# Optimization experiments

Measured on AMD Instinct MI355X. Metric: run time of the kernel, lower is better.

Reference implementation:

```python
import jax, jax.numpy as jnp
from jax import lax
import numpy as np

D_MODEL = 2048
BATCH = 2
SEQ = 4096
DEPTH = 2

GRID_W = 64
CTX_LEN = 256
BRANCH = 1024
N_BRANCH = 3
EPS = 1e-6

RW_HEADS = 16
RW_HD = 64
RW_LORA = 64
RW_GN_EPS = 64e-5
RW_SHIFT = 3 * BRANCH + 4 * RW_LORA

AT_HEADS = 8
AT_KV = 2
AT_HD = 128
Q_BLOCK = 128
ROPE_THETA = 10000.0

ML_HEADS = 4
ML_DK = 128
ML_DV = 256
ML_CHUNK = 128
GATE_CAP = 15.0

IN_SIZES = (RW_SHIFT, BRANCH,
            AT_HEADS * AT_HD, AT_KV * AT_HD, AT_KV * AT_HD, BRANCH,
            ML_HEADS * ML_DK, ML_HEADS * ML_DK, ML_HEADS * ML_DV, BRANCH, 4 * ML_HEADS, BRANCH,
            N_BRANCH * D_MODEL)
D_IN = sum(IN_SIZES)


def rms_norm(x, g):
    xf = x.astype(jnp.float32)
    y = xf * lax.rsqrt(jnp.mean(xf * xf, axis=-1, keepdims=True) + EPS)
    return (y * g.astype(jnp.float32)).astype(x.dtype)


def segment_neighbours(u, n_ctx):
    L = u.shape[1]
    pos = jnp.arange(L)
    zero = jnp.zeros((), u.dtype)
    prev = jnp.pad(u[:, :-1], ((0, 0), (1, 0), (0, 0)))
    nxt = jnp.pad(u[:, 1:], ((0, 0), (0, 1), (0, 0)))
    prev = jnp.where((pos == n_ctx)[None, :, None], zero, prev)
    nxt = jnp.where((pos == n_ctx - 1)[None, :, None], zero, nxt)
    return prev, nxt


def axial_rope(x, cos, sin):
    shp = x.shape
    q = AT_HD // 4
    xs = x.reshape(*shp[:-1], 2, 2, q)
    x1, x2 = xs[..., 0, :], xs[..., 1, :]
    expand = (1,) * (x.ndim - 3)
    c = cos.reshape(cos.shape[0], *expand, 2, q).astype(x.dtype)
    s = sin.reshape(sin.shape[0], *expand, 2, q).astype(x.dtype)
    return jnp.stack([x1 * c - x2 * s, x1 * s + x2 * c], axis=-2).reshape(shp)


def rwkv7_scan(r, w, a, b, k, v):
    Bsz, L, H, N = r.shape

    def step(S, inp):
        r_t, w_t, a_t, b_t, k_t, v_t = inp
        sa = jnp.einsum('bhvk,bhk->bhv', S, a_t)
        S = S * w_t[:, :, None, :] + sa[..., None] * b_t[:, :, None, :] + v_t[..., None] * k_t[:, :, None, :]
        return S, jnp.einsum('bhvk,bhk->bhv', S, r_t)

    S0 = jnp.zeros((Bsz, H, N, N), jnp.float32)
    xs = tuple(jnp.swapaxes(t, 0, 1) for t in (r, w, a, b, k, v))
    _, y = lax.scan(step, S0, xs)
    return jnp.swapaxes(y, 0, 1)


def rwkv7_branch(xr, xk, xv, xwd, xad, w_up, w0, a_up, a0, k_k, k_a, r_k, ln_w, ln_b, bwd):
    f32 = jnp.float32
    Bsz, L, _ = xr.shape
    heads = lambda t: t.astype(f32).reshape(Bsz, L, RW_HEADS, RW_HD)
    r, k, v = heads(xr), heads(xk), heads(xv)
    kk = k * k_k.astype(f32).reshape(RW_HEADS, RW_HD)
    kk = kk / jnp.maximum(jnp.linalg.norm(kk, axis=-1, keepdims=True), 1e-12)
    k_a = k_a.astype(f32).reshape(RW_HEADS, RW_HD)
    outs = []
    for d, order in ((0, None), (1, bwd)):
        wd = xwd[..., d * RW_LORA:(d + 1) * RW_LORA].astype(f32)
        ad = xad[..., d * RW_LORA:(d + 1) * RW_LORA].astype(f32)
        w_log = -jax.nn.softplus(-(w0[d].astype(f32) + jnp.tanh(wd) @ w_up[d].astype(f32))) - 0.5
        decay = heads(jnp.exp(-jnp.exp(w_log)))
        a = heads(jax.nn.sigmoid(a0[d].astype(f32) + ad @ a_up[d].astype(f32)))
        kd = k * (1.0 + (a - 1.0) * k_a)
        seqs = (r, decay, -kk, kk * a, kd, v)
        if order is not None:
            seqs = tuple(jnp.take(t, order, axis=1) for t in seqs)
        y_d = rwkv7_scan(*seqs)
        if order is not None:
            y_d = jnp.take(y_d, order, axis=1)
        outs.append(y_d)
    y = outs[0] + outs[1]
    mu = jnp.mean(y, axis=-1, keepdims=True)
    var = jnp.mean(jnp.square(y - mu), axis=-1, keepdims=True)
    y = (y - mu) * lax.rsqrt(var + RW_GN_EPS) * ln_w.astype(f32).reshape(RW_HEADS, RW_HD) \
        + ln_b.astype(f32).reshape(RW_HEADS, RW_HD)
    bonus = jnp.sum(r * k * r_k.astype(f32), axis=-1, keepdims=True) * v
    return (y + bonus).reshape(Bsz, L, BRANCH)


def gqa_branch(q, k, v, q_g, k_g, cos, sin, n_ctx):
    Bsz, L, _ = q.shape
    grp = AT_HEADS // AT_KV
    q = rms_norm(q.reshape(Bsz, L, AT_KV, grp, AT_HD), q_g)
    k = rms_norm(k.reshape(Bsz, L, AT_KV, AT_HD), k_g)
    v = v.reshape(Bsz, L, AT_KV, AT_HD)
    q = axial_rope(q, cos, sin) * (AT_HD ** -0.5)
    k = axial_rope(k, cos, sin)

    def attend(qb, keys, vals):
        s = jnp.einsum('bqgrd,bkgd->bgrqk', qb, keys).astype(jnp.float32)
        p = jax.nn.softmax(s, axis=-1).astype(vals.dtype)
        return jnp.einsum('bgrqk,bkgd->bqgrd', p, vals)

    out_c = attend(q[:, :n_ctx], k[:, :n_ctx], v[:, :n_ctx]).reshape(Bsz, n_ctx, BRANCH)
    n_lat = L - n_ctx
    nb = n_lat // Q_BLOCK
    ql = q[:, n_ctx:].reshape(Bsz, nb, Q_BLOCK, AT_KV, grp, AT_HD)
    ql = jnp.moveaxis(ql, 1, 0)
    out_l = lax.map(lambda blk: attend(blk, k, v), ql)
    out_l = jnp.moveaxis(out_l, 0, 1).reshape(Bsz, n_lat, BRANCH)
    return jnp.concatenate([out_c, out_l], axis=1)


def mlstm_chunk_scan(q, k, v, logi, logf):
    Bsz, H, L, _ = q.shape
    nc = L // ML_CHUNK
    chunks = lambda t: jnp.moveaxis(t.reshape(Bsz, H, nc, ML_CHUNK, *t.shape[3:]), 2, 0)
    tri = jnp.tril(jnp.ones((ML_CHUNK, ML_CHUNK), bool))

    def step(carry, inp):
        C, n, m = carry
        qc, kc, vc, li, lf = inp
        b = jnp.cumsum(lf, axis=-1)
        g = b[..., -1]
        dmat = jnp.where(tri, b[..., :, None] - b[..., None, :] + li[..., None, :], -jnp.inf)
        m_inter = b + m[..., None]
        m_t = jnp.maximum(m_inter, jnp.max(dmat, axis=-1))
        w_inter = jnp.exp(m_inter - m_t)
        s = jnp.einsum('bhtd,bhsd->bhts', qc, kc) * jnp.exp(dmat - m_t[..., None])
        num = w_inter[..., None] * jnp.einsum('bhtd,bhdv->bhtv', qc, C) + jnp.einsum('bhts,bhsv->bhtv', s, vc)
        den = w_inter * jnp.einsum('bhtd,bhd->bht', qc, n) + jnp.sum(s, axis=-1)
        h = num / jnp.maximum(jnp.abs(den), jnp.exp(-m_t))[..., None]
        loga = g[..., None] - b + li
        m_new = jnp.maximum(g + m, jnp.max(loga, axis=-1))
        carry_scale = jnp.exp(g + m - m_new)
        wa = jnp.exp(loga - m_new[..., None])
        C = carry_scale[..., None, None] * C + jnp.einsum('bhs,bhsd,bhsv->bhdv', wa, kc, vc)
        n = carry_scale[..., None] * n + jnp.einsum('bhs,bhsd->bhd', wa, kc)
        return (C, n, m_new), h

    init = (jnp.zeros((Bsz, H, ML_DK, ML_DV), jnp.float32),
            jnp.zeros((Bsz, H, ML_DK), jnp.float32),
            jnp.zeros((Bsz, H), jnp.float32))
    _, h = lax.scan(step, init, tuple(chunks(t) for t in (q, k, v, logi, logf)))
    return jnp.moveaxis(h, 0, 2).reshape(Bsz, H, L, ML_DV)


def mlstm_branch(q, k, v, o, gate_pre, gate_b, norm_g, bwd):
    f32 = jnp.float32
    Bsz, L, _ = q.shape
    to_heads = lambda t, dh: jnp.swapaxes(t.astype(f32).reshape(Bsz, L, ML_HEADS, dh), 1, 2)
    q = to_heads(q, ML_DK) * (ML_DK ** -0.5)
    k = to_heads(k, ML_DK)
    v = to_heads(v, ML_DV)
    pre = gate_pre.astype(f32).reshape(Bsz, L, 4, ML_HEADS) + gate_b.astype(f32)
    pre = GATE_CAP * jnp.tanh(pre / GATE_CAP)
    pre = jnp.transpose(pre, (0, 2, 3, 1))
    logi = pre[:, 0:2]
    logf = jax.nn.log_sigmoid(pre[:, 2:4])
    h_f = mlstm_chunk_scan(q, k, v, logi[:, 0], logf[:, 0])
    flip = lambda t: jnp.take(t, bwd, axis=2)
    h_b = flip(mlstm_chunk_scan(flip(q), flip(k), flip(v), flip(logi[:, 1]), flip(logf[:, 1])))
    h = jnp.swapaxes(h_f + h_b, 1, 2)
    h = rms_norm(h, norm_g.reshape(ML_HEADS, ML_DV)).reshape(Bsz, L, BRANCH)
    return jax.nn.sigmoid(o.astype(f32)) * h


def hybrid_layer(z, mod_c, mod_l, norm_g, w_in, shift_mu, rw_w_up, rw_w0, rw_a_up, rw_a0,
                 rw_k_k, rw_k_a, rw_r_k, rw_ln_w, rw_ln_b, at_q_g, at_k_g, ml_gate_b, ml_norm_g,
                 w_branch, w_out, cos, sin, bwd, n_ctx):
    Bsz, L, _ = z.shape
    sh_c, sc_c, gt_c = jnp.split(mod_c, 3, axis=-1)
    sh_l, sc_l, gt_l = jnp.split(mod_l, 3, axis=-1)
    z_c, z_l = z[:, :n_ctx], z[:, n_ctx:]
    h = jnp.concatenate([rms_norm(z_c, norm_g) * (1 + sc_c) + sh_c,
                         rms_norm(z_l, norm_g) * (1 + sc_l[:, None]) + sh_l[:, None]], axis=1)
    proj = h @ w_in
    split_idx = tuple(int(i) for i in np.cumsum(IN_SIZES)[:-1])
    (rw_s, rw_g, at_q, at_k, at_v, at_g, ml_q, ml_k, ml_v, ml_o, ml_if, ml_g, merge) = \
        jnp.split(proj, split_idx, axis=-1)

    prev, nxt = segment_neighbours(rw_s, n_ctx)
    rw_s = rw_s + shift_mu[0] * (prev - rw_s) + shift_mu[1] * (nxt - rw_s)
    xr, xk, xv, xwd, xad = jnp.split(rw_s, (BRANCH, 2 * BRANCH, 3 * BRANCH, 3 * BRANCH + 2 * RW_LORA), axis=-1)
    y_a = rwkv7_branch(xr, xk, xv, xwd, xad, rw_w_up, rw_w0, rw_a_up, rw_a0, rw_k_k, rw_k_a,
                       rw_r_k, rw_ln_w, rw_ln_b, bwd).astype(z.dtype) * jax.nn.silu(rw_g)
    y_b = gqa_branch(at_q, at_k, at_v, at_q_g, at_k_g, cos, sin, n_ctx) * jax.nn.silu(at_g)
    y_c = mlstm_branch(ml_q, ml_k, ml_v, ml_o, ml_if, ml_gate_b, ml_norm_g, bwd).astype(z.dtype) * jax.nn.silu(ml_g)

    ys = jnp.stack([y_a, y_b, y_c], axis=2)
    branch = jnp.einsum('blnc,ncd->blnd', ys, w_branch)
    gates = jax.nn.sigmoid(merge).reshape(Bsz, L, N_BRANCH, D_MODEL)
    out = jnp.sum(gates * branch, axis=2) @ w_out
    return jnp.concatenate([z_c + gt_c * out[:, :n_ctx],
                            z_l + gt_l[:, None] * out[:, n_ctx:]], axis=1)


def setup_inputs(seed: int = 0) -> dict:
    key = jax.random.key(seed)
    ks = iter(jax.random.split(key, 40))
    f32 = jnp.float32
    nrm = lambda shape, s: jax.random.normal(next(ks), shape, f32) * s
    D = D_MODEL
    x = nrm((BATCH, SEQ, D), 1.0)
    c = nrm((BATCH, D), 1.0)
    ctx = nrm((BATCH, CTX_LEN, D), 1.0)
    c_ctx = nrm((D,), 1.0)
    norm_g = 1.0 + nrm((DEPTH, D), 0.02)
    w_ada = nrm((DEPTH, D, 3 * D), 0.5 * D ** -0.5)
# ... rest of the reference not shown
```

## Files before the change

### kernel.hip

```cpp
#include <hip/hip_runtime.h>
#include <hip/hip_cooperative_groups.h>
#include <cstdio>
#include <cstdint>

constexpr int D = 2048, BATCH = 2, SEQ = 4096, NCTX = 256, L = NCTX + SEQ, M = BATCH * L, DEPTH = 2;
constexpr int NIN = 17168, NP = 17152;
constexpr int BR = 1024;
constexpr int C_R = 0, C_K = 1024, C_V = 2048, C_WD = 3072, C_AD = 3200, C_RWG = 3328, C_ATQ = 4352, C_ATK = 5376, C_ATV = 5632,
              C_ATG = 5888, C_MLQ = 6912, C_MLK = 7424, C_MLV = 7936, C_MLO = 8960, C_MLG = 9984, C_MRG = 11008;
constexpr int GATE_COL = 9984;
constexpr int SIV = 9 * 64;

namespace cg = cooperative_groups;
typedef _Float16 f16;
typedef _Float16 f16x8 __attribute__((ext_vector_type(8)));
typedef _Float16 f16x4 __attribute__((ext_vector_type(4)));
typedef _Float16 f16x2 __attribute__((ext_vector_type(2)));
typedef float f32x4 __attribute__((ext_vector_type(4)));
typedef float f32x2 __attribute__((ext_vector_type(2)));
typedef unsigned u32x4 __attribute__((ext_vector_type(4)));

constexpr size_t MiB = 1u << 20;
constexpr size_t al(size_t x) { return (x + 255) / 256 * 256; }
constexpr size_t WS_CTL = 0;
constexpr size_t WS_MODV = 1 * MiB;
constexpr size_t WS_WIN = WS_MODV + al((size_t)2 * 3 * 6144 * 4);
// ... 21 lines not shown
#ifndef PROBE_PHASE
#define PROBE_PHASE 0
#endif
constexpr int NT = 512;
constexpr int LDS_BYTES = 152 * 1024;

struct Args { const float* in[25]; float* out; unsigned char* ws; int ph_lo, ph_hi; };

__device__ __forceinline__ int ltid() { int t = threadIdx.x; asm volatile("" : "+v"(t)); return t; }
__device__ __forceinline__ int lbid() { int t = blockIdx.x; asm volatile("" : "+s"(t)); return t; }
__device__ __forceinline__ float wave_sum(float v) {
#pragma unroll
  for (int o = 32; o >= 1; o >>= 1) v += __shfl_xor(v, o);
  return v;
}
__device__ __forceinline__ float wave_max(float v) {
#pragma unroll
  for (int o = 32; o >= 1; o >>= 1) v = fmaxf(v, __shfl_xor(v, o));
  return v;
}
__device__ __forceinline__ float sigm_f(float x) { return __builtin_amdgcn_rcpf(1.f + __expf(-x)); }
__device__ __forceinline__ float silu_f(float x) { return x * sigm_f(x); }
__device__ __forceinline__ float tanh_f(float x) { const float t = __expf(-2.f * fabsf(x)); return copysignf((1.f - t) * __builtin_amdgcn_rcpf(1.f + t), x); }
__device__ __forceinline__ float softplus_f(float x) { return x > 20.f ? x : log1pf(expf(x)); }
__device__ __forceinline__ unsigned pkh(float lo, float hi) { f32x2 v = {lo, hi}; f16x2 h = __builtin_convertvector(v, f16x2); return __builtin_bit_cast(unsigned, h); }

__device__ __forceinline__ const float* zrow(const Args& a, int l, int m) {
  if (l > 0) return (const float*)(a.ws + WS_Z) + (size_t)m * D;
  const int b = m / L, t = m % L;
  return t < NCTX ? a.in[2] + ((size_t)b * NCTX + t) * D : a.in[0] + ((size_t)b * SEQ + (t - NCTX)) * D;
// ... 67 lines not shown
    const float* mv = modv + (size_t)(t < NCTX ? 2 : b) * 6144;
    f32x4 v[8]; float ss = 0.f;
#pragma unroll
    for (int j = 0; j < 8; ++j) { v[j] = *(const f32x4*)(zr + 4 * (lane + 64 * j)); ss += v[j].x * v[j].x + v[j].y * v[j].y + v[j].z * v[j].z + v[j].w * v[j].w; }
    const float rstd = rsqrtf(wave_sum(ss) * (1.f / D) + 1e-6f);
#pragma unroll
    for (int j = 0; j < 8; ++j) { const int k = 4 * (lane + 64 * j);
      const f32x4 g = *(const f32x4*)(ng + k), sh = *(const f32x4*)(mv + k), sc = *(const f32x4*)(mv + 2048 + k);
      v[j] = (v[j] * rstd * g) * (1.f + sc) + sh;
      uint2 o; o.x = pkh(v[j].x, v[j].y); o.y = pkh(v[j].z, v[j].w); *(uint2*)(H + (size_t)m * D + k) = o; }
    float gsum = 0.f;
#pragma unroll 4
    for (int g = 0; g < 16; ++g) { float p = 0.f;
#pragma unroll
      for (int j = 0; j < 8; ++j) { const f32x4 w = *(const f32x4*)(wg + g * 2048 + 4 * (lane + 64 * j)); p += v[j].x * w.x + v[j].y * w.y + v[j].z * w.z + v[j].w * w.w; }
      p = wave_sum(p); if (lane == g) gsum = p; }
    if (lane < 16) GP[(size_t)m * 16 + lane] = gsum;
  }
}

template <class Epi>
__device__ __forceinline__ void simple_gemm(const f16* A, int lda, const f16* Bt, int ldb, int Mrows, int Ncols, int K, const Epi& epi) {
  const int tid = ltid(), lane = tid & 63, wave = tid >> 6, fr = lane & 15, fq = lane >> 4;
  const int gw = lbid() * 8 + wave, NGW = gridDim.x * 8;
  const int ntn = Ncols / 64, nun = (Mrows / 64) * ntn;
  for (int u = gw; u < nun; u += NGW) {
    const int tm = u / ntn, tn = u % ntn;
    f32x4 acc[4][4];
#pragma unroll
    for (int i = 0; i < 4; ++i)
#pragma unroll
// ... 134 lines not shown
#undef PG8_UB
}
struct EpiP { static constexpr bool PERM = true; f16* O; int coff;
    __device__ __forceinline__ void operator()(const f32x4 (&acc)[2][2][4][2], const Unit& u, int wr, int wc, int fr, int fq) const {
        const int row0 = u.pm * BM + wr * 64 + fr, col0 = coff + u.pn * BM + wc * 32 + 8 * fq;
#pragma unroll
        for (int ai = 0; ai < 2; ++ai)
#pragma unroll
            for (int m = 0; m < 4; ++m) { f16* rowp = O + (size_t)(row0 + ai * HALF + m * 16) * NP + col0;
#pragma unroll
                for (int bj = 0; bj < 2; ++bj) { const f32x4 v0 = acc[ai][bj][m][0], v1 = acc[ai][bj][m][1];
                    u32x4 w; w.x = pkh(v0[0], v0[1]); w.y = pkh(v0[2], v0[3]); w.z = pkh(v1[0], v1[1]); w.w = pkh(v1[2], v1[3]);
                    *(u32x4*)(rowp + bj * HALF) = w; } }
    }
};
struct EpiBr { static constexpr bool PERM = true; f16* G3; f16* G3b; const f16* P; f16* MRG;
    __device__ __forceinline__ void operator()(const f32x4 (&acc)[2][2][4][2], const Unit& u, int wr, int wc, int fr, int fq) const {
        const int row0 = u.pm * BM + wr * 64 + fr, colg = u.pn * BM + wc * 32 + 8 * fq, br = u.pn >> 3, col0 = colg - br * D;
        f16* Ob = MRG ? MRG : G3b + (size_t)(br - 1) * M * D;
#pragma unroll
        for (int ai = 0; ai < 2; ++ai)
#pragma unroll
            for (int m = 0; m < 4; ++m) { const int row = row0 + ai * HALF + m * 16;
#pragma unroll
                for (int bj = 0; bj < 2; ++bj) { const f32x4 v0 = acc[ai][bj][m][0], v1 = acc[ai][bj][m][1];
                    const f16x8 gp = *(const f16x8*)(P + (size_t)row * NP + C_MRG + colg + bj * HALF);
                    float o[8];
#pragma unroll
                    for (int e = 0; e < 8; ++e) o[e] = (e < 4 ? v0[e] : v1[e - 4]) * __builtin_amdgcn_rcpf(1.f + __expf(-(float)gp[e]));
                    if (MRG) { const f16x8 x1 = *(const f16x8*)(G3b + (size_t)row * D + col0 + bj * HALF), x2 = *(const f16x8*)(G3b + (size_t)M * D + (size_t)row * D + col0 + bj * HALF);
#pragma unroll
                        for (int e = 0; e < 8; ++e) o[e] += (float)x1[e] + (float)x2[e]; }
                    u32x4 w; w.x = pkh(o[0], o[1]); w.y = pkh(o[2], o[3]); w.z = pkh(o[4], o[5]); w.w = pkh(o[6], o[7]);
                    *(u32x4*)(Ob + (size_t)row * D + col0 + bj * HALF) = w; } }
    }
};
struct EpiZ { static constexpr bool PERM = false; Args a; int l;
    __device__ __forceinline__ void operator()(const f32x4 (&acc)[2][2][4][2], const Unit& u, int wr, int wc, int fr, int fq) const {
        const int row0 = u.pm * BM + wr * 64 + fr, col0 = u.pn * BM + wc * 32 + 4 * fq;
        float* Z = (float*)(a.ws + WS_Z); const float* modv = (const float*)(a.ws + WS_MODV) + (size_t)l * 3 * 6144 + 4096;
#pragma unroll
        for (int ai = 0; ai < 2; ++ai)
#pragma unroll
            for (int m = 0; m < 4; ++m) { const int row = row0 + ai * HALF + m * 16; const int b = row / L, t = row % L;
                const float* zr = zrow(a, l, row); const float* gt = modv + (size_t)(t < NCTX ? 2 : b) * 6144;
#pragma unroll
                for (int bj = 0; bj < 2; ++bj)
#pragma unroll
                    for (int n = 0; n < 2; ++n) { const int c = col0 + bj * HALF + n * 16;
                        const f32x4 zo = *(const f32x4*)(zr + c), gv = *(const f32x4*)(gt + c);
                        *(f32x4*)(Z + (size_t)row * D + c) = zo + gv * acc[ai][bj][m][n]; } }
    }
};
}

__device__ __forceinline__ float shifted(const f16* P, const float* mu, int m, int col) {
  const int t = m % L; const float s = (float)P[(size_t)m * NP + col];
  const float pv = (t == 0 || t == NCTX) ? 0.f : (float)P[(size_t)(m - 1) * NP + col];
  const float nx = (t == L - 1 || t == NCTX - 1) ? 0.f : (float)P[(size_t)(m + 1) * NP + col];
  return s + mu[col] * (pv - s) + mu[3328 + col] * (nx - s);
}
template <int CTRL> __device__ __forceinline__ float dppx(float x) { return __int_as_float(__builtin_amdgcn_update_dpp(0, __float_as_int(x), CTRL, 0xF, 0xF, true)); }
__device__ __forceinline__ float wsum_fast(float x) { x += dppx<0xB1>(x); x += dppx<0x4E>(x); x += dppx<0x141>(x); x += dppx<0x140>(x); x += __shfl_xor(x, 16); x += __shfl_xor(x, 32); return x; }

namespace pp {
constexpr int WTP = 72, RAWP = 456, XAP = 72;
constexpr int OFF_WT = 0, OFF_RAW = OFF_WT + 4 * 64 * WTP * 2, OFF_XA = OFF_RAW + 34 * RAWP * 2, OFF_SH = OFF_XA + 4 * 32 * XAP * 2, OFF_NR = OFF_SH + 3 * 32 * 64 * 4, OFF_END = OFF_NR + 256;
static_assert(OFF_END <= LDS_BYTES, "prep LDS");
}
__device__ __forceinline__ void ph_prep(const Args& a, int l, unsigned char* lds, int part = 3, int b0 = 0, int nb = 0) {
  using namespace pp;
  const int tid = ltid(), lane = tid & 63, wave = __builtin_amdgcn_readfirstlane(tid >> 6), fr = lane & 15, fq = lane >> 4;
  const f16* P = (const f16*)(a.ws + WS_P);
  const float* mu = a.in[8] + (size_t)l * 2 * 3328;
  f16* WT = (f16*)(lds + OFF_WT); f16* RAW = (f16*)(lds + OFF_RAW); f16* XA = (f16*)(lds + OFF_XA); float* SH = (float*)(lds + OFF_SH); float* NRI = (float*)(lds + OFF_NR);
  float* SI = (float*)(a.ws + WS_SI); float* RKD = (float*)(a.ws + WS_RKD);
  int cur_h = -1;
  const int NU = 272 * 16;
  f16x8 pre[4];
#define PREP_LOAD(u_) do { const int h_ = (u_) & 15, m0_ = ((u_) >> 4) * 32; \
    _Pragma("unroll") for (int i = 0; i < 4; ++i) { const int q = tid + NT * i; if (q < 34 * 56) { const int row = q / 56, cu = q % 56; int mm = m0_ - 1 + row; mm = mm < 0 ? 0 : (mm > M - 1 ? M - 1 : mm); \
      const int col = cu < 24 ? (cu >> 3) * 1024 + h_ * 64 + (cu & 7) * 8 : C_WD + (cu - 24) * 8; pre[i] = *(const f16x8*)(P + (size_t)mm * NP + col); } } } while (0)
  if ((part & 1) && lbid() < NU) PREP_LOAD(lbid());
  if (part & 1)
  for (int u = lbid(); u < NU; u += gridDim.x) {
    const int tid = ltid(), lane = tid & 63, wave = __builtin_amdgcn_readfirstlane(tid >> 6), fr = lane & 15, fq = lane >> 4;
    const int h = u & 15, m0 = (u >> 4) * 32, b = m0 / L, t0 = m0 % L;
    __syncthreads();
    if (h != cur_h) { cur_h = h;
#pragma unroll 4
      for (int i = tid; i < 4 * 64 * 64; i += NT) { const int mt = i >> 12, j = (i >> 6) & 63, c = i & 63, d = mt >> 1;
// ... 11 lines not shown
      for (int hf = 0; hf < 2; ++hf) { const f16x8 pv = *(const f16x8*)(rp + hf * 8), cv = *(const f16x8*)(rp + RAWP + hf * 8), nv = *(const f16x8*)(rp + 2 * RAWP + hf * 8);
        const float* m0p = mu + C_WD + c0 + hf * 8; f16x8 o;
#pragma unroll
        for (int e = 0; e < 8; ++e) { const float sv = (float)cv[e], p = zp ? 0.f : (float)pv[e], n = zn ? 0.f : (float)nv[e];
          float x = sv + m0p[e] * (p - sv) + m0p[3328 + e] * (n - sv); if (!(mt & 1)) x = tanh_f(x); o[e] = (f16)x; }
        *(f16x8*)(XA + (mt * 32 + tok) * XAP + j0 + hf * 8) = o; } }
#pragma unroll
    for (int it = 0; it < 2; ++it) { const int q = tid + NT * it; if (q < 32 * 24) { const int tok = q / 24, g8 = q % 24, seg = g8 >> 3, ch = (g8 & 7) * 8, t = t0 + tok;
        const bool zp = (t == 0 || t == NCTX), zn = (t == L - 1 || t == NCTX - 1);
        const f16* rp = RAW + tok * RAWP + g8 * 8; const f16x8 pv = *(const f16x8*)rp, cv = *(const f16x8*)(rp + RAWP), nv = *(const f16x8*)(rp + 2 * RAWP);
        const float* m0p = mu + seg * 1024 + h * 64 + ch; float o[8];
#pragma unroll
        for (int e = 0; e < 8; ++e) { const float sv = (float)cv[e], p = zp ? 0.f : (float)pv[e], n = zn ? 0.f : (float)nv[e]; o[e] = sv + m0p[e] * (p - sv) + m0p[3328 + e] * (n - sv); }
        float* dst = SH + (seg * 32 + tok) * 64 + ch; *(f32x4*)dst = (f32x4){o[0], o[1], o[2], o[3]}; *(f32x4*)(dst + 4) = (f32x4){o[4], o[5], o[6], o[7]}; } }
    __syncthreads();
    { const int c = h * 64 + lane; const float kkw = a.in[13][l * 1024 + c], rkw = a.in[15][l * 1024 + c];
      float r4[4], k4[4], v4[4], n2[4], rk[4];
#pragma unroll
      for (int tk = 0; tk < 4; ++tk) { const int tok = 4 * wave + tk; r4[tk] = SH[(0 * 32 + tok) * 64 + lane]; k4[tk] = SH[(1 * 32 + tok) * 64 + lane]; v4[tk] = SH[(2 * 32 + tok) * 64 + lane];
        const float kk = k4[tk] * kkw; n2[tk] = kk * kk; rk[tk] = r4[tk] * k4[tk] * rkw; }
#pragma unroll
      for (int tk = 0; tk < 4; ++tk) { n2[tk] = wsum_fast(n2[tk]); rk[tk] = wsum_fast(rk[tk]); }
#pragma unroll
      for (int tk = 0; tk < 4; ++tk) { const int tok = 4 * wave + tk; const float inv = 1.f / fmaxf(sqrtf(n2[tk]), 1e-12f);
        float* o = SI + ((size_t)(b * 16 + h) * L + t0 + tok) * SIV + lane;
        o[0] = r4[tk]; o[64] = k4[tk] * kkw * inv; o[128] = v4[tk];
        if (lane == 0) { NRI[tok] = inv; RKD[(size_t)(m0 + tok) * 16 + h] = rk[tk]; } } }
    const int ti = wave & 1, d = (wave >> 1) & 1, chalf = wave >> 2;
    f32x4 acc[2][2];
#pragma unroll
    for (int m2 = 0; m2 < 2; ++m2)
#pragma unroll
      for (int c2 = 0; c2 < 2; ++c2) { acc[m2][c2] = (f32x4){0.f, 0.f, 0.f, 0.f};
#pragma unroll
        for (int ks = 0; ks < 2; ++ks) acc[m2][c2] = __builtin_amdgcn_mfma_f32_16x16x32_f16(*(const f16x8*)(XA + ((2 * d + m2) * 32 + 16 * ti + fr) * XAP + ks * 32 + fq * 8),
                                                                                             *(const f16x8*)(WT + ((2 * d + m2) * 64 + 16 * (2 * chalf + c2) + fr) * WTP + ks * 32 + fq * 8), acc[m2][c2], 0, 0, 0); }
    __syncthreads();
#pragma unroll
    for (int c2 = 0; c2 < 2; ++c2) { const int ch = 16 * (2 * chalf + c2) + fr, c = h * 64 + ch;
      const float kkw = a.in[13][l * 1024 + c], kaw = a.in[14][l * 1024 + c], w0v = a.in[10][(l * 2 + d) * 1024 + c], a0v = a.in[12][(l * 2 + d) * 1024 + c];
#pragma unroll
      for (int r = 0; r < 4; ++r) { const int tok = 16 * ti + 4 * fq + r; const float k = SH[(1 * 32 + tok) * 64 + ch]; const float kk = k * kkw * NRI[tok];
        const float wl = w0v + acc[0][c2][r]; const float dec = __expf(-0.6065306597126334f * sigm_f(wl));
        const float ag = sigm_f(a0v + acc[1][c2][r]);
        float* o = SI + ((size_t)(b * 16 + h) * L + t0 + tok) * SIV + (3 + 3 * d) * 64 + ch;
        o[0] = dec; o[64] = kk * ag; o[128] = k * (1.f + (ag - 1.f) * kaw); } }
  }
#undef PREP_LOAD
  __syncthreads();
  f16* QN = (f16*)(a.ws + WS_QN); f16* KN = (f16*)(a.ws + WS_KN);
  f32x2* cst = (f32x2*)lds;
  for (int i = tid; i < 64 * 32; i += NT) { const int pos = i >> 5, fi = i & 31; const float ang = (float)pos * powf(10000.f, -(float)(2 * fi) / 64.f); cst[i] = (f32x2){cosf(ang), sinf(ang)}; }
  __syncthreads();
  if (nb == 0) nb = gridDim.x;
  const int gw = (lbid() - b0) * 8 + wave, NGW = nb * 8;
  const int ax = lane >> 5, fi = lane & 31;
  if (part & 2)
  for (int m = gw; m < M; m += NGW) {
    const int t = m % L; const f16* pr = P + (size_t)m * NP;
    float x1[10], x2[10], ss[10];
#pragma unroll
// ... 130 lines not shown
  x0 += dpp<0x4E>(x0); x1 += dpp<0x4E>(x1); q0 += dpp<0x4E>(q0); q1 += dpp<0x4E>(q1);
  x0 += dpp<0x141>(x0); x1 += dpp<0x141>(x1); q0 += dpp<0x141>(q0); q1 += dpp<0x141>(q1);
  const float sa0 = -x0, sa1 = -x1;
  float y0 = 0.f, y1 = 0.f, z0 = 0.f, z1 = 0.f;
#pragma unroll
  for (int k = 0; k < 4; ++k) {
    S0[k] = t0[k] + sa0 * bb[k]; S1[k] = t1[k] + sa1 * bb[k];
    S0[k + 4] = t0[k + 4] + sa0 * bb[k + 4]; S1[k + 4] = t1[k + 4] + sa1 * bb[k + 4];
    y0 += S0[k] * r[k]; y1 += S1[k] * r[k]; z0 += S0[k + 4] * r[k + 4]; z1 += S1[k + 4] * r[k + 4]; }
  yp = (f32x2){y0 + z0, y1 + z1};
  return (f32x2){q0, q1};
}
__device__ __forceinline__ void scan_unit(const Args& a, int u, unsigned char* ldsb) {
  const int tid = ltid(), wave = tid >> 6;
  const int dir = u & 1, bh = u >> 1, b = bh >> 4, h = bh & 15;
  const float* SI = (const float*)(a.ws + WS_SI) + (size_t)bh * L * SIV;
  float* Y = (float*)(a.ws + WS_YRW) + (size_t)dir * M * 1024 + (size_t)b * L * 1024 + h * 64;
  float* sbuf = (float*)ldsb;
  constexpr int NC = L / T;
  if (wave >= 4) {
    const int lt = tid - 256;
    f32x4 regs[12];
    auto issue = [&](int c) {
#pragma unroll
      for (int j = 0; j < 12; ++j) { const int un = lt + 256 * j, s = un / 96, q = un % 96; const int t = scan_tok(dir, c * T + s);
        const float* src = SI + (size_t)t * SIV + (q < 48 ? q * 4 : (3 + 3 * dir) * 64 + (q - 48) * 4);
        regs[j] = *(const f32x4*)src; }
    };
    auto commit = [&](int c) {
      float* dst = sbuf + (c & 1) * BUFF;
#pragma unroll
      for (int j = 0; j < 12; ++j) { const int un = lt + 256 * j, s = un / 96, q = un % 96; *(f32x4*)(dst + s * STEPF + q * 4) = regs[j]; }
    };
    issue(0); commit(0);
    __syncthreads();
    for (int c = 0; c < NC; ++c) {
      if (c + 1 < NC) { issue(c + 1); commit(c + 1); }
      __syncthreads();
    }
  } else {
    const int p = tid >> 3, ks = tid & 7;
    float S0[8], S1[8];
#pragma unroll
    for (int k = 0; k < 8; ++k) { S0[k] = 0.f; S1[k] = 0.f; }
    __syncthreads();
    for (int c = 0; c < NC; ++c) {
      lcf* buf = (lcf*)(sbuf + (c & 1) * BUFF) + ks * 8; lcf* vb = (lcf*)(sbuf + (c & 1) * BUFF) + 128 + 2 * p;
// ... 283 lines not shown
  else { const int v = u - 256; b = v >> 3; hq = v & 7; t0 = 0; seq = NCTX; }
  const size_t m0 = (size_t)b * L + t0, k0 = (size_t)b * L; const int g = hq >> 2;
  const f16* Kh = (const f16*)(a.ws + WS_KN) + k0 * 512 + g * 128;
  attn_dense_body((const f16*)(a.ws + WS_QN) + m0 * 1024 + hq * 128, Kh, Kh + 256, (float*)(a.ws + WS_AO) + m0 * 1024 + hq * 128, seq, lds);
}
}

template <int CTRL> __device__ __forceinline__ float dppf(float x) { return __int_as_float(__builtin_amdgcn_update_dpp(0, __float_as_int(x), CTRL, 0xF, 0xF, true)); }
__device__ __forceinline__ float red16(float x) { x += dppf<0xB1>(x); x += dppf<0x4E>(x); x += dppf<0x141>(x); x += dppf<0x140>(x); return x; }
__device__ __forceinline__ void ph_post(const Args& a, int l, int part = 3, int b0 = 0, int nb = 0) {
  const int tid = ltid(), lane = tid & 63, wave = tid >> 6;
  if (nb == 0) nb = gridDim.x;
  const int gw = (lbid() - b0) * 8 + wave, NGW = nb * 8;
  const f16* P = (const f16*)(a.ws + WS_P); f16* Y = (f16*)(a.ws + WS_Y);
  const float* YRW = (const float*)(a.ws + WS_YRW); const float* AO = (const float*)(a.ws + WS_AO); const float* HM = (const float*)(a.ws + WS_HM);
  const float* SI = (const float*)(a.ws + WS_SI); const float* RKD = (const float*)(a.ws + WS_RKD);
  for (int m = gw; m < M; m += NGW) {
    const int lane = ltid() & 63, hq = lane >> 4, c4 = (lane & 15) * 4;
    const int b = m / L, t = m % L; const f16* pr = P + (size_t)m * NP; f16* yr = Y + (size_t)m * 3072;
    if (part & 1) {
    f32x4 ya[4], yb[4], vv[4], lw[4], lb[4]; f16x4 ga[4]; float rk[4];
#pragma unroll
    for (int g = 0; g < 4; ++g) { const int h = 4 * g + hq, c = h * 64 + c4;
      ya[g] = *(const f32x4*)(YRW + (size_t)m * 1024 + c); yb[g] = *(const f32x4*)(YRW + (size_t)(M + m) * 1024 + c);
      vv[g] = *(const f32x4*)(SI + ((size_t)(b * 16 + h) * L + t) * SIV + 128 + c4); ga[g] = *(const f16x4*)(pr + C_RWG + c);
      lw[g] = *(const f32x4*)(a.in[16] + l * 1024 + c); lb[g] = *(const f32x4*)(a.in[17] + l * 1024 + c); rk[g] = RKD[(size_t)m * 16 + h]; }
#pragma unroll
    for (int g = 0; g < 4; ++g) { const int c = (4 * g + hq) * 64 + c4; const f32x4 y = ya[g] + yb[g];
      const float mu = red16(y.x + y.y + y.z + y.w) * (1.f / 64.f); const f32x4 dv = y - mu;
      const float var = red16(dv.x * dv.x + dv.y * dv.y + dv.z * dv.z + dv.w * dv.w) * (1.f / 64.f); const float rs = rsqrtf(var + 64e-5f);
      float o[4];
#pragma unroll
      for (int e = 0; e < 4; ++e) o[e] = (dv[e] * rs * lw[g][e] + lb[g][e] + rk[g] * vv[g][e]) * silu_f((float)ga[g][e]);
      uint2 w; w.x = pkh(o[0], o[1]); w.y = pkh(o[2], o[3]); *(uint2*)(yr + c) = w; }
    }
    if (part & 2) {
    f32x4 ao[4]; f16x4 gb[4];
#pragma unroll
    for (int j = 0; j < 4; ++j) { const int c = j * 256 + lane * 4; ao[j] = *(const f32x4*)(AO + (size_t)m * 1024 + c); gb[j] = *(const f16x4*)(pr + C_ATG + c); }
    f32x4 ha[4], hb[4], ng[4]; f16x4 go[4], gg[4];
// ... 167 lines not shown
  if (ltid() == 0) (void)xb_add(&bar2[XB_XCNT(xb_xcc_id())], 1u);
  { pg8::Gemm g{(const f16*)(a.ws + WS_H), (const f16*)(a.ws + WS_WIN) + (size_t)NT_RW * 256 * D, D, D, D, 1 << 20, 0}; pg8::StaticOrder So; So.init(M, NP - NT_RW * 256, NB, bx - NSCAN);
    pg8::gemm_phase((PG8_LAS unsigned char*)lds, g, So, pg8::EpiP{(f16*)(a.ws + WS_P), NT_RW * 256}); }
  sub_barrier(bar2, st2, (unsigned)NB);
  ph_prep(a, l, lds, 2, NSCAN, NB);
  sub_barrier(bar2, st2, (unsigned)NB);
  unsigned* ctr = (unsigned*)(a.ws + WS_CTL) + 64 * (1 + l);
  volatile unsigned* slot = (volatile unsigned*)(lds + LDS_BYTES - 64);
  int u = mix_grab(ctr, slot);
  while (u < 64) { ml::mlstm_unit(a, l, u, lds); u = mix_grab(ctr, slot); }
  while (u < 336) { att::attn_unit(a, u - 64, (char*)lds); u = mix_grab(ctr, slot); }
  sub_barrier(bar2, st2, (unsigned)NB);
  ph_post(a, l, 2, NSCAN, NB);
  sub_barrier(bar2, st2, (unsigned)NB);
  { pg8::Gemm g{(const f16*)(a.ws + WS_Y), (const f16*)(a.ws + WS_WBR), 3072, BR, BR, 8, 1024}; pg8::StaticOrder So; So.init(M, 2 * D, NB, bx - NSCAN, 8);
    pg8::gemm_phase((PG8_LAS unsigned char*)lds, g, So, pg8::EpiBr{(f16*)(a.ws + WS_G3), (f16*)(a.ws + WS_G3B), (const f16*)(a.ws + WS_P), nullptr}); }
  if (l + 1 < DEPTH) ph_convert(a, l + 1, lds, 1, NSCAN, NB);
}

__global__ void __launch_bounds__(NT) mega(Args a) {
  extern __shared__ __attribute__((aligned(16))) unsigned char lds[];
  { volatile XLAS unsigned* st0 = (volatile XLAS unsigned*)((XLAS unsigned char*)lds + (LDS_BYTES - 48)); if (threadIdx.x < 6) st0[threadIdx.x] = 0u; }
  __syncthreads();
  (void)xcd_barrier_post((unsigned*)(a.ws + WS_CTL) + 4096, (volatile XLAS unsigned*)((XLAS unsigned char*)lds + (LDS_BYTES - 32)));
#define GRID_SYNC() do { XcdBarrier xb_; xb_.bar = (unsigned*)(a.ws + WS_CTL) + 4096; xb_.x = xb_xcc_id(); xb_.st = (volatile XLAS unsigned*)((XLAS unsigned char*)lds + (LDS_BYTES - 32)); xcd_barrier(xb_); } while (0)
  const f16* P = (const f16*)(a.ws + WS_P);
  ph_modv(a, lds);
  GRID_SYNC();
#pragma unroll 1
  for (int l = 0; l < DEPTH; ++l) {
    ph_convert(a, l, lds, l == 0 ? 3 : 2); __syncthreads(); ph_norm(a, l, lds);
    GRID_SYNC();
    { pg8::Gemm g{(const f16*)(a.ws + WS_H), (const f16*)(a.ws + WS_WIN), D, D, D, 1 << 20, 0}; pg8::StaticOrder So; So.init(M, NT_RW * 256, gridDim.x, lbid());
      pg8::gemm_phase((PG8_LAS unsigned char*)lds, g, So, pg8::EpiP{(f16*)(a.ws + WS_P), 0}); }
    GRID_SYNC();
    ph_prep(a, l, lds, 1);
    GRID_SYNC();
    ph_mix(a, l, lds);
    GRID_SYNC();
    ph_post(a, l, 1);
    GRID_SYNC();
    { pg8::Gemm g{(const f16*)(a.ws + WS_Y), (const f16*)(a.ws + WS_WBR), 3072, BR, BR, 8, 1024}; pg8::StaticOrder So; So.init(M, D, gridDim.x, lbid());
      pg8::gemm_phase((PG8_LAS unsigned char*)lds, g, So, pg8::EpiBr{(f16*)(a.ws + WS_G3), (f16*)(a.ws + WS_G3B), P, (f16*)(a.ws + WS_MRG)}); }
    GRID_SYNC();
    { pg8::Gemm g{(const f16*)(a.ws + WS_MRG), (const f16*)(a.ws + WS_WOUT), D, D, D, 1 << 20, 0}; pg8::StaticOrder So; So.init(M, D, gridDim.x, lbid());
      pg8::gemm_phase((PG8_LAS unsigned char*)lds, g, So, pg8::EpiZ{a, l}); }
    GRID_SYNC();
  }
  ph_final(a);
}

extern "C" void kernel_launch(void* const* d_in, const int* in_sizes, int n_in, void* d_out, int out_size, void* d_ws, size_t ws_size, hipStream_t stream) {
  static int grid_blocks = 0;
  if (grid_blocks == 0) {
    if (n_in != 25 || out_size != BATCH * SEQ * D || ws_size < WS_END) { fprintf(stderr, "kernel_launch: bad shapes n_in %d out %d ws %zu (need %zu)\n", n_in, out_size, ws_size, (size_t)WS_END); grid_blocks = -1; return; }
    if (hipFuncSetAttribute((const void*)mega, hipFuncAttributeMaxDynamicSharedMemorySize, LDS_BYTES) != hipSuccess) { fprintf(stderr, "kernel_launch: LDS attribute failed\n"); grid_blocks = -1; return; }
    int dev = 0, cus = 0, per_cu = 0;
    hipGetDevice(&dev); hipDeviceGetAttribute(&cus, hipDeviceAttributeMultiprocessorCount, dev);
// ... 14 lines not shown
```

Baseline: 4.056 ms.

## Pack RWKV scan inputs as fp16 staged in LDS, split branch merge into separate sum pass

The RWKV prep phase now stages per-token scan inputs (r, k, v, adjusted k, gate terms) in LDS as fp16 and fp32 in a packed 1408-byte record, then writes them to global with coalesced 16-byte stores. This replaces strided fp32 writes and roughly halves SI traffic read by the scan and post phases. The branch-projection epilogue no longer fuses the three-branch sum; a separate ph_sum3 pass with an extra grid sync does it instead. The layer-0 convert is hoisted before the first grid sync, and the norm phase uses a DPP-based wave reduction. Storing scan inputs in fp16 may reduce precision, and the extra pass adds memory traffic and a barrier.

```diff
diff --git a/kernel.hip b/kernel.hip
--- a/kernel.hip
+++ b/kernel.hip
@@ -10,6 +10,7 @@
               C_ATG = 5888, C_MLQ = 6912, C_MLK = 7424, C_MLV = 7936, C_MLO = 8960, C_MLG = 9984, C_MRG = 11008;
 constexpr int GATE_COL = 9984;
 constexpr int SIV = 9 * 64;
+constexpr int SIR = 1408;
 
 namespace cg = cooperative_groups;
 typedef _Float16 f16;
@@ -61,6 +62,9 @@
   for (int o = 32; o >= 1; o >>= 1) v += __shfl_xor(v, o);
   return v;
 }
+template <int CTRL> __device__ __forceinline__ float dppx(float x) { return __int_as_float(__builtin_amdgcn_update_dpp(0, __float_as_int(x), CTRL, 0xF, 0xF, true)); }
+__device__ __forceinline__ float wsum_fast(float x) { x += dppx<0xB1>(x); x += dppx<0x4E>(x); x += dppx<0x141>(x); x += dppx<0x140>(x); x += __shfl_xor(x, 16); x += __shfl_xor(x, 32); return x; }
+
 __device__ __forceinline__ float wave_max(float v) {
 #pragma unroll
   for (int o = 32; o >= 1; o >>= 1) v = fmaxf(v, __shfl_xor(v, o));
@@ -158,7 +162,7 @@
     for (int g = 0; g < 16; ++g) { float p = 0.f;
 #pragma unroll
       for (int j = 0; j < 8; ++j) { const f32x4 w = *(const f32x4*)(wg + g * 2048 + 4 * (lane + 64 * j)); p += v[j].x * w.x + v[j].y * w.y + v[j].z * w.z + v[j].w * w.w; }
-      p = wave_sum(p); if (lane == g) gsum = p; }
+      p = wsum_fast(p); if (lane == g) gsum = p; }
     if (lane < 16) GP[(size_t)m * 16 + lane] = gsum;
   }
 }
@@ -323,10 +327,10 @@
                     *(u32x4*)(rowp + bj * HALF) = w; } }
     }
 };
-struct EpiBr { static constexpr bool PERM = true; f16* G3; f16* G3b; const f16* P; f16* MRG;
+struct EpiBr { static constexpr bool PERM = true; f16* G3; f16* G3b; const f16* P;
     __device__ __forceinline__ void operator()(const f32x4 (&acc)[2][2][4][2], const Unit& u, int wr, int wc, int fr, int fq) const {
         const int row0 = u.pm * BM + wr * 64 + fr, colg = u.pn * BM + wc * 32 + 8 * fq, br = u.pn >> 3, col0 = colg - br * D;
-        f16* Ob = MRG ? MRG : G3b + (size_t)(br - 1) * M * D;
+        f16* Ob = br == 0 ? G3 : G3b + (size_t)(br - 1) * M * D;
 #pragma unroll
         for (int ai = 0; ai < 2; ++ai)
 #pragma unroll
@@ -334,13 +338,10 @@
 #pragma unroll
                 for (int bj = 0; bj < 2; ++bj) { const f32x4 v0 = acc[ai][bj][m][0], v1 = acc[ai][bj][m][1];
                     const f16x8 gp = *(const f16x8*)(P + (size_t)row * NP + C_MRG + colg + bj * HALF);
-                    float o[8];
-#pragma unroll
-                    for (int e = 0; e < 8; ++e) o[e] = (e < 4 ? v0[e] : v1[e - 4]) * __builtin_amdgcn_rcpf(1.f + __expf(-(float)gp[e]));
-                    if (MRG) { const f16x8 x1 = *(const f16x8*)(G3b + (size_t)row * D + col0 + bj * HALF), x2 = *(const f16x8*)(G3b + (size_t)M * D + (size_t)row * D + col0 + bj * HALF);
-#pragma unroll
-                        for (int e = 0; e < 8; ++e) o[e] += (float)x1[e] + (float)x2[e]; }
-                    u32x4 w; w.x = pkh(o[0], o[1]); w.y = pkh(o[2], o[3]); w.z = pkh(o[4], o[5]); w.w = pkh(o[6], o[7]);
+                    float gg[8];
+#pragma unroll
+                    for (int e = 0; e < 8; ++e) gg[e] = 1.f / (1.f + __expf(-(float)gp[e]));
+                    u32x4 w; w.x = pkh(v0[0] * gg[0], v0[1] * gg[1]); w.y = pkh(v0[2] * gg[2], v0[3] * gg[3]); w.z = pkh(v1[0] * gg[4], v1[1] * gg[5]); w.w = pkh(v1[2] * gg[6], v1[3] * gg[7]);
                     *(u32x4*)(Ob + (size_t)row * D + col0 + bj * HALF) = w; } }
     }
 };
@@ -369,9 +370,6 @@
   const float nx = (t == L - 1 || t == NCTX - 1) ? 0.f : (float)P[(size_t)(m + 1) * NP + col];
   return s + mu[col] * (pv - s) + mu[3328 + col] * (nx - s);
 }
-template <int CTRL> __device__ __forceinline__ float dppx(float x) { return __int_as_float(__builtin_amdgcn_update_dpp(0, __float_as_int(x), CTRL, 0xF, 0xF, true)); }
-__device__ __forceinline__ float wsum_fast(float x) { x += dppx<0xB1>(x); x += dppx<0x4E>(x); x += dppx<0x141>(x); x += dppx<0x140>(x); x += __shfl_xor(x, 16); x += __shfl_xor(x, 32); return x; }
-
 namespace pp {
 constexpr int WTP = 72, RAWP = 456, XAP = 72;
 constexpr int OFF_WT = 0, OFF_RAW = OFF_WT + 4 * 64 * WTP * 2, OFF_XA = OFF_RAW + 34 * RAWP * 2, OFF_SH = OFF_XA + 4 * 32 * XAP * 2, OFF_NR = OFF_SH + 3 * 32 * 64 * 4, OFF_END = OFF_NR + 256;
@@ -383,7 +381,7 @@
   const f16* P = (const f16*)(a.ws + WS_P);
   const float* mu = a.in[8] + (size_t)l * 2 * 3328;
   f16* WT = (f16*)(lds + OFF_WT); f16* RAW = (f16*)(lds + OFF_RAW); f16* XA = (f16*)(lds + OFF_XA); float* SH = (float*)(lds + OFF_SH); float* NRI = (float*)(lds + OFF_NR);
-  float* SI = (float*)(a.ws + WS_SI); float* RKD = (float*)(a.ws + WS_RKD);
+  float* RKD = (float*)(a.ws + WS_RKD);
   int cur_h = -1;
   const int NU = 272 * 16;
   f16x8 pre[4];
@@ -425,6 +423,17 @@
         for (int e = 0; e < 8; ++e) { const float sv = (float)cv[e], p = zp ? 0.f : (float)pv[e], n = zn ? 0.f : (float)nv[e]; o[e] = sv + m0p[e] * (p - sv) + m0p[3328 + e] * (n - sv); }
         float* dst = SH + (seg * 32 + tok) * 64 + ch; *(f32x4*)dst = (f32x4){o[0], o[1], o[2], o[3]}; *(f32x4*)(dst + 4) = (f32x4){o[4], o[5], o[6], o[7]}; } }
     __syncthreads();
+    const int ti = wave & 1, d = (wave >> 1) & 1, chalf = wave >> 2;
+    f32x4 acc[2][2];
+#pragma unroll
+    for (int m2 = 0; m2 < 2; ++m2)
+#pragma unroll
+      for (int c2 = 0; c2 < 2; ++c2) { acc[m2][c2] = (f32x4){0.f, 0.f, 0.f, 0.f};
+#pragma unroll
+        for (int ks = 0; ks < 2; ++ks) acc[m2][c2] = __builtin_amdgcn_mfma_f32_16x16x32_f16(*(const f16x8*)(XA + ((2 * d + m2) * 32 + 16 * ti + fr) * XAP + ks * 32 + fq * 8),
+                                                                                             *(const f16x8*)(WT + ((2 * d + m2) * 64 + 16 * (2 * chalf + c2) + fr) * WTP + ks * 32 + fq * 8), acc[m2][c2], 0, 0, 0); }
+    __syncthreads();
+    unsigned char* SR = lds + OFF_RAW;
     { const int c = h * 64 + lane; const float kkw = a.in[13][l * 1024 + c], rkw = a.in[15][l * 1024 + c];
       float r4[4], k4[4], v4[4], n2[4], rk[4];
 #pragma unroll
@@ -434,18 +443,9 @@
       for (int tk = 0; tk < 4; ++tk) { n2[tk] = wsum_fast(n2[tk]); rk[tk] = wsum_fast(rk[tk]); }
 #pragma unroll
       for (int tk = 0; tk < 4; ++tk) { const int tok = 4 * wave + tk; const float inv = 1.f / fmaxf(sqrtf(n2[tk]), 1e-12f);
-        float* o = SI + ((size_t)(b * 16 + h) * L + t0 + tok) * SIV + lane;
-        o[0] = r4[tk]; o[64] = k4[tk] * kkw * inv; o[128] = v4[tk];
+        f16* o = (f16*)(SR + tok * SIR) + lane;
+        o[0] = (f16)r4[tk]; o[64] = (f16)(k4[tk] * kkw * inv); o[128] = (f16)v4[tk];
         if (lane == 0) { NRI[tok] = inv; RKD[(size_t)(m0 + tok) * 16 + h] = rk[tk]; } } }
-    const int ti = wave & 1, d = (wave >> 1) & 1, chalf = wave >> 2;
-    f32x4 acc[2][2];
-#pragma unroll
-    for (int m2 = 0; m2 < 2; ++m2)
-#pragma unroll
-      for (int c2 = 0; c2 < 2; ++c2) { acc[m2][c2] = (f32x4){0.f, 0.f, 0.f, 0.f};
-#pragma unroll
-        for (int ks = 0; ks < 2; ++ks) acc[m2][c2] = __builtin_amdgcn_mfma_f32_16x16x32_f16(*(const f16x8*)(XA + ((2 * d + m2) * 32 + 16 * ti + fr) * XAP + ks * 32 + fq * 8),
-                                                                                             *(const f16x8*)(WT + ((2 * d + m2) * 64 + 16 * (2 * chalf + c2) + fr) * WTP + ks * 32 + fq * 8), acc[m2][c2], 0, 0, 0); }
     __syncthreads();
 #pragma unroll
     for (int c2 = 0; c2 < 2; ++c2) { const int ch = 16 * (2 * chalf + c2) + fr, c = h * 64 + ch;
@@ -454,8 +454,12 @@
       for (int r = 0; r < 4; ++r) { const int tok = 16 * ti + 4 * fq + r; const float k = SH[(1 * 32 + tok) * 64 + ch]; const float kk = k * kkw * NRI[tok];
         const float wl = w0v + acc[0][c2][r]; const float dec = __expf(-0.6065306597126334f * sigm_f(wl));
         const float ag = sigm_f(a0v + acc[1][c2][r]);
-        float* o = SI + ((size_t)(b * 16 + h) * L + t0 + tok) * SIV + (3 + 3 * d) * 64 + ch;
-        o[0] = dec; o[64] = kk * ag; o[128] = k * (1.f + (ag - 1.f) * kaw); } }
+        unsigned char* o = SR + tok * SIR + 384 + d * 512;
+        ((float*)o)[ch] = dec; ((f16*)(o + 256))[ch] = (f16)(kk * ag); ((f16*)(o + 384))[ch] = (f16)(k * (1.f + (ag - 1.f) * kaw)); } }
+    __syncthreads();
+    { unsigned char* dstg = a.ws + WS_SI + ((size_t)(b * 16 + h) * L + t0) * SIR;
+#pragma unroll
+      for (int i = 0; i < 6; ++i) { const int q = tid + NT * i; if (q < 32 * SIR / 16) *(u32x4*)(dstg + (size_t)q * 16) = *(const u32x4*)(SR + q * 16); } }
   }
 #undef PREP_LOAD
   __syncthreads();
@@ -616,23 +620,25 @@
 __device__ __forceinline__ void scan_unit(const Args& a, int u, unsigned char* ldsb) {
   const int tid = ltid(), wave = tid >> 6;
   const int dir = u & 1, bh = u >> 1, b = bh >> 4, h = bh & 15;
-  const float* SI = (const float*)(a.ws + WS_SI) + (size_t)bh * L * SIV;
+  const unsigned char* SIb = a.ws + WS_SI + (size_t)bh * L * SIR;
   float* Y = (float*)(a.ws + WS_YRW) + (size_t)dir * M * 1024 + (size_t)b * L * 1024 + h * 64;
   float* sbuf = (float*)ldsb;
   constexpr int NC = L / T;
   if (wave >= 4) {
     const int lt = tid - 256;
-    f32x4 regs[12];
+    u32x4 regs[7];
     auto issue = [&](int c) {
 #pragma unroll
-      for (int j = 0; j < 12; ++j) { const int un = lt + 256 * j, s = un / 96, q = un % 96; const int t = scan_tok(dir, c * T + s);
-        const float* src = SI + (size_t)t * SIV + (q < 48 ? q * 4 : (3 + 3 * dir) * 64 + (q - 48) * 4);
-        regs[j] = *(const f32x4*)src; }
+      for (int j = 0; j < 7; ++j) { const int un = lt + 256 * j, s = un / 56, q = un % 56; const int t = scan_tok(dir, c * T + s);
+        regs[j] = *(const u32x4*)(SIb + (size_t)t * SIR + (q < 24 ? q * 16 : 384 + dir * 512 + (q - 24) * 16)); }
     };
     auto commit = [&](int c) {
       float* dst = sbuf + (c & 1) * BUFF;
 #pragma unroll
-      for (int j = 0; j < 12; ++j) { const int un = lt + 256 * j, s = un / 96, q = un % 96; *(f32x4*)(dst + s * STEPF + q * 4) = regs[j]; }
+      for (int j = 0; j < 7; ++j) { const int un = lt + 256 * j, s = un / 56, q = un % 56; float* d0 = dst + s * STEPF;
+        if (q >= 24 && q < 40) { *(u32x4*)(d0 + 192 + (q - 24) * 4) = regs[j]; }
+        else { const f16x8 hv = __builtin_bit_cast(f16x8, regs[j]); float* dd = d0 + (q < 24 ? q * 8 : (q < 48 ? 256 + (q - 40) * 8 : 320 + (q - 48) * 8));
+          *(f32x4*)dd = (f32x4){(float)hv[0], (float)hv[1], (float)hv[2], (float)hv[3]}; *(f32x4*)(dd + 4) = (f32x4){(float)hv[4], (float)hv[5], (float)hv[6], (float)hv[7]}; } }
     };
     issue(0); commit(0);
     __syncthreads();
@@ -946,7 +952,7 @@
   const int gw = (lbid() - b0) * 8 + wave, NGW = nb * 8;
   const f16* P = (const f16*)(a.ws + WS_P); f16* Y = (f16*)(a.ws + WS_Y);
   const float* YRW = (const float*)(a.ws + WS_YRW); const float* AO = (const float*)(a.ws + WS_AO); const float* HM = (const float*)(a.ws + WS_HM);
-  const float* SI = (const float*)(a.ws + WS_SI); const float* RKD = (const float*)(a.ws + WS_RKD);
+  const unsigned char* SIp = a.ws + WS_SI; const float* RKD = (const float*)(a.ws + WS_RKD);
   for (int m = gw; m < M; m += NGW) {
     const int lane = ltid() & 63, hq = lane >> 4, c4 = (lane & 15) * 4;
     const int b = m / L, t = m % L; const f16* pr = P + (size_t)m * NP; f16* yr = Y + (size_t)m * 3072;
@@ -955,7 +961,7 @@
 #pragma unroll
     for (int g = 0; g < 4; ++g) { const int h = 4 * g + hq, c = h * 64 + c4;
       ya[g] = *(const f32x4*)(YRW + (size_t)m * 1024 + c); yb[g] = *(const f32x4*)(YRW + (size_t)(M + m) * 1024 + c);
-      vv[g] = *(const f32x4*)(SI + ((size_t)(b * 16 + h) * L + t) * SIV + 128 + c4); ga[g] = *(const f16x4*)(pr + C_RWG + c);
+      { const f16x4 vh = *(const f16x4*)(SIp + ((size_t)(b * 16 + h) * L + t) * SIR + 256 + c4 * 2); vv[g] = (f32x4){(float)vh[0], (float)vh[1], (float)vh[2], (float)vh[3]}; } ga[g] = *(const f16x4*)(pr + C_RWG + c);
       lw[g] = *(const f32x4*)(a.in[16] + l * 1024 + c); lb[g] = *(const f32x4*)(a.in[17] + l * 1024 + c); rk[g] = RKD[(size_t)m * 16 + h]; }
 #pragma unroll
     for (int g = 0; g < 4; ++g) { const int c = (4 * g + hq) * 64 + c4; const f32x4 y = ya[g] + yb[g];
@@ -1153,7 +1159,7 @@
   ph_post(a, l, 2, NSCAN, NB);
   sub_barrier(bar2, st2, (unsigned)NB);
   { pg8::Gemm g{(const f16*)(a.ws + WS_Y), (const f16*)(a.ws + WS_WBR), 3072, BR, BR, 8, 1024}; pg8::StaticOrder So; So.init(M, 2 * D, NB, bx - NSCAN, 8);
-    pg8::gemm_phase((PG8_LAS unsigned char*)lds, g, So, pg8::EpiBr{(f16*)(a.ws + WS_G3), (f16*)(a.ws + WS_G3B), (const f16*)(a.ws + WS_P), nullptr}); }
+    pg8::gemm_phase((PG8_LAS unsigned char*)lds, g, So, pg8::EpiBr{(f16*)(a.ws + WS_G3), (f16*)(a.ws + WS_G3B), (const f16*)(a.ws + WS_P)}); }
   if (l + 1 < DEPTH) ph_convert(a, l + 1, lds, 1, NSCAN, NB);
 }
 
@@ -1164,11 +1170,12 @@
   (void)xcd_barrier_post((unsigned*)(a.ws + WS_CTL) + 4096, (volatile XLAS unsigned*)((XLAS unsigned char*)lds + (LDS_BYTES - 32)));
 #define GRID_SYNC() do { XcdBarrier xb_; xb_.bar = (unsigned*)(a.ws + WS_CTL) + 4096; xb_.x = xb_xcc_id(); xb_.st = (volatile XLAS unsigned*)((XLAS unsigned char*)lds + (LDS_BYTES - 32)); xcd_barrier(xb_); } while (0)
   const f16* P = (const f16*)(a.ws + WS_P);
-  ph_modv(a, lds);
+  ph_modv(a, lds); __syncthreads(); ph_convert(a, 0, lds, 3);
   GRID_SYNC();
 #pragma unroll 1
   for (int l = 0; l < DEPTH; ++l) {
-    ph_convert(a, l, lds, l == 0 ? 3 : 2); __syncthreads(); ph_norm(a, l, lds);
+    if (l > 0) { ph_convert(a, l, lds, 2); __syncthreads(); }
+    ph_norm(a, l, lds);
     GRID_SYNC();
     { pg8::Gemm g{(const f16*)(a.ws + WS_H), (const f16*)(a.ws + WS_WIN), D, D, D, 1 << 20, 0}; pg8::StaticOrder So; So.init(M, NT_RW * 256, gridDim.x, lbid());
       pg8::gemm_phase((PG8_LAS unsigned char*)lds, g, So, pg8::EpiP{(f16*)(a.ws + WS_P), 0}); }
@@ -1180,7 +1187,9 @@
     ph_post(a, l, 1);
     GRID_SYNC();
     { pg8::Gemm g{(const f16*)(a.ws + WS_Y), (const f16*)(a.ws + WS_WBR), 3072, BR, BR, 8, 1024}; pg8::StaticOrder So; So.init(M, D, gridDim.x, lbid());
-      pg8::gemm_phase((PG8_LAS unsigned char*)lds, g, So, pg8::EpiBr{(f16*)(a.ws + WS_G3), (f16*)(a.ws + WS_G3B), P, (f16*)(a.ws + WS_MRG)}); }
+      pg8::gemm_phase((PG8_LAS unsigned char*)lds, g, So, pg8::EpiBr{(f16*)(a.ws + WS_G3), (f16*)(a.ws + WS_G3B), P}); }
+    GRID_SYNC();
+    ph_sum3(a);
     GRID_SYNC();
     { pg8::Gemm g{(const f16*)(a.ws + WS_MRG), (const f16*)(a.ws + WS_WOUT), D, D, D, 1 << 20, 0}; pg8::StaticOrder So; So.init(M, D, gridDim.x, lbid());
       pg8::gemm_phase((PG8_LAS unsigned char*)lds, g, So, pg8::EpiZ{a, l}); }
```

New measurement: 3.961 ms. 2.3% less time.
